# Kernel tuning notes

Measured on AMD Instinct MI355X. Metric: run time of the kernel, lower is better.

Reference implementation:

```python
"""Hybrid latent-token backbone for a diffusion / flow-matching generator (DEPTH interleaved layers).

Inputs:  x (BATCH, SEQ, D_MODEL) noisy latent tokens on a raster grid of width GRID_W,
         c (BATCH, D_MODEL) per-sample conditioning vector,
         ctx (BATCH, CTX_LEN, D_MODEL) context tokens (un-noised prefix of the same trunk),
         c_ctx (D_MODEL,) learned constant conditioning vector for context tokens,
         plus all layer parameters.
Output:  latent stream (BATCH, SEQ, D_MODEL).

Layer i: [half-step SwiGLU] -> [token mixer (i mod 2): 0 = bidirectional HGRN2, 1 = chunked spatial-gating MLP]
         -> [half-step SwiGLU]; every sub-layer is adaLN-modulated and post-normalised with DeepNorm:
         x <- LayerNorm(alpha * x + gate * sublayer(x * (1 + scale) + shift)).
"""
import jax, jax.numpy as jnp
from jax import lax

D_MODEL = 1024
BATCH = 32
SEQ = 2048
DEPTH = 2

GRID_W = 64
CTX_LEN = 256
N_MIXERS = 2
N_HGRN = (DEPTH + N_MIXERS - 1) // N_MIXERS
N_CMLP = DEPTH // N_MIXERS
HG_HEADS = 8
HG_DK = D_MODEL // HG_HEADS
HG_DV = D_MODEL // HG_HEADS
HG_CHUNK = 64
CM_CHUNK = 128
CM_GROUPS = 8
CM_INNER = 3 * D_MODEL
FFN_HIDDEN = ((8 * D_MODEL // 3 + 127) // 128) * 128
DN_ALPHA = (2 * DEPTH) ** 0.25
DN_BETA = (8 * DEPTH) ** -0.25
LN_EPS = 1e-5
RMS_EPS = 1e-6
N_MOD = 9


def layer_norm(x, g, b):
    xf = x.astype(jnp.float32)
    mu = jnp.mean(xf, axis=-1, keepdims=True)
    var = jnp.mean(jnp.square(xf - mu), axis=-1, keepdims=True)
    return ((xf - mu) * lax.rsqrt(var + LN_EPS) * g + b).astype(x.dtype)


def modulation(cond, w_mod, b_mod):
    m = jax.nn.silu(cond) @ w_mod + b_mod
    return m.reshape(m.shape[:-1] + (N_MOD, D_MODEL))


def modulate(x, m, k):
    return x * (1 + m[..., 3 * k + 1, :]) + m[..., 3 * k, :]


def post_norm_update(x, y, m, k, g, b):
    return layer_norm(DN_ALPHA * x + m[..., 3 * k + 2, :] * y, g, b)


def swiglu(h, w_in, w_out):
    gate, up = jnp.split(h @ w_in, 2, axis=-1)
    return (jax.nn.silu(gate) * up) @ w_out


def macaron_half_ffn(x, m, k, w_in, w_out, g, b):
    return post_norm_update(x, 0.5 * swiglu(modulate(x, m, k), w_in, w_out), m, k, g, b)


def gla_chunkwise(q, k, v, logf, s0):
    """Per-channel gated linear recurrence S_t = diag(f_t) S_{t-1} + k_t v_t^T, o_t = S_t^T q_t.
    q, k, logf: (B, H, L, dk); v: (B, H, L, dv); s0: (B, H, dk, dv). Chunkwise form, float32."""
    bsz, nh, length, dk = q.shape
    dv = v.shape[-1]
    n = length // HG_CHUNK

    def blocks(t):
        return t.reshape(bsz, nh, n, HG_CHUNK, t.shape[-1]).transpose(2, 0, 1, 3, 4)

    q, k, v, logf = blocks(q), blocks(k), blocks(v), blocks(logf)
    b = jnp.cumsum(logf, axis=-2)
    b_last = b[..., -1:, :]
    q_in = q * jnp.exp(b)
    k_in = k * jnp.exp(-b)
    k_out = k * jnp.exp(b_last - b)
    lower = jnp.tril(jnp.ones((HG_CHUNK, HG_CHUNK), dtype=bool))
    scores = jnp.where(lower, jnp.einsum('nbhtd,nbhsd->nbhts', q_in, k_in), 0.0)
    o_intra = jnp.einsum('nbhts,nbhse->nbhte', scores, v)
    kv_chunk = jnp.einsum('nbhsd,nbhse->nbhde', k_out, v)
    decay_chunk = jnp.exp(b_last[..., 0, :])

    def step(state, xs):
        q_c, dec_c, kv_c = xs
        o_c = jnp.einsum('bhtd,bhde->bhte', q_c, state)
        return dec_c[..., None] * state + kv_c, o_c

    s_final, o_inter = lax.scan(step, s0, (q_in, decay_chunk, kv_chunk))
    o = (o_intra + o_inter).transpose(1, 2, 0, 3, 4).reshape(bsz, nh, length, dv)
    return o, s_final


def hgrn2_project(h, w_in, lb):
    bsz, length, _ = h.shape
    p = (h @ w_in).astype(jnp.float32)
    p = p.reshape(bsz, length, 5, HG_HEADS, HG_DK).transpose(2, 0, 3, 1, 4)
    q = jax.nn.silu(p[0])
    i = p[1]
    lbb = lb[:, None]
    f = lbb + (1 - lbb) * jax.nn.sigmoid(p[2:4])
    return q, i, 1 - f, jnp.log(f), p[4]


def hgrn2_readout(o, g, norm_w, w_out):
    bsz, nh, length, dv = o.shape
    o = o * lax.rsqrt(jnp.mean(o * o, axis=-1, keepdims=True) + RMS_EPS) * norm_w
    o = o * jax.nn.silu(g)
    return o.transpose(0, 2, 1, 3).reshape(bsz, length, nh * dv).astype(w_out.dtype) @ w_out


def hgrn2_mixer(hx, hc, w_in, lb, norm_w, w_out, ctx_out):
    """Bidirectional HGRN2. Context: own forward + backward scans from zero state.
    Latent: each direction starts from that direction's final context state."""
    qx, ix, kx, lfx, gx = hgrn2_project(hx, w_in, lb)
    qc, ic, kc, lfc, gc = hgrn2_project(hc, w_in, lb)
    s0 = jnp.zeros((hc.shape[0], HG_HEADS, HG_DK, HG_DV), jnp.float32)
    rev = lambda t: jnp.flip(t, axis=2)
    oc_f, sc_f = gla_chunkwise(qc, kc[0], ic, lfc[0], s0)
    oc_b, sc_b = gla_chunkwise(rev(qc), rev(kc[1]), rev(ic), rev(lfc[1]), s0)
    ox_f, _ = gla_chunkwise(qx, kx[0], ix, lfx[0], sc_f)
    ox_b, _ = gla_chunkwise(rev(qx), rev(kx[1]), rev(ix), rev(lfx[1]), sc_b)
    yx = hgrn2_readout(ox_f + rev(ox_b), gx, norm_w, w_out)
    yc = hgrn2_readout(oc_f + rev(oc_b), gc, norm_w, w_out) if ctx_out else None
    return yx, yc


def chunk_mlp(h, n_chunks, w_in, v_g, v_b, w_s, b_s, w_out):
    """gMLP spatial gating inside chunks of CM_CHUNK positions, full (bidirectional) W_s per group.
    h: (B, L, D); w_s: (G, C, C); b_s: (G, C)."""
    bsz, length, _ = h.shape
    u, v = jnp.split(jax.nn.gelu(h @ w_in), 2, axis=-1)
    v = layer_norm(v, v_g, v_b)
    v = v.reshape(bsz, n_chunks, CM_CHUNK, CM_GROUPS, CM_INNER // CM_GROUPS)
    v = jnp.einsum('gts,bnsgc->bntgc', w_s, v) + b_s.T[None, None, :, :, None]
    return (u * v.reshape(bsz, length, CM_INNER)) @ w_out


def setup_inputs(seed: int = 0) -> dict:
    key = jax.random.key(seed)
    ks = jax.random.split(key, 24)
    nrm = lambda k, shape, s: jax.random.normal(k, shape, jnp.float32) * s
    d = D_MODEL
    return {
        "x": nrm(ks[0], (BATCH, SEQ, d), 1.0),
        "c": nrm(ks[1], (BATCH, d), 1.0),
        "ctx": nrm(ks[2], (BATCH, CTX_LEN, d), 1.0),
        "c_ctx": nrm(ks[3], (d,), 1.0),
        "mod_w": nrm(ks[4], (DEPTH, d, N_MOD * d), 0.5 * d ** -0.5),
        "mod_b": nrm(ks[5], (DEPTH, N_MOD * d), 0.02),
        "ln_g": 1.0 + nrm(ks[6], (DEPTH, 3, d), 0.02),
        "ln_b": nrm(ks[7], (DEPTH, 3, d), 0.02),
        "ffn_w_in": nrm(ks[8], (DEPTH, 2, d, 2 * FFN_HIDDEN), d ** -0.5),
        "ffn_w_out": nrm(ks[9], (DEPTH, 2, FFN_HIDDEN, d), DN_BETA * FFN_HIDDEN ** -0.5),
        "hg_w_in": nrm(ks[10], (N_HGRN, d, 5 * d), d ** -0.5),
        "hg_lower_bounds": nrm(ks[11], (2, DEPTH + 1, d), 0.1),
        "hg_norm_w": 1.0 + nrm(ks[12], (N_HGRN, HG_DV), 0.02),
        "hg_w_out": nrm(ks[13], (N_HGRN, d, d), DN_BETA * d ** -0.5),
        "cm_w_in": nrm(ks[14], (N_CMLP, d, 2 * CM_INNER), d ** -0.5),
        "cm_v_g": 1.0 + nrm(ks[15], (N_CMLP, CM_INNER), 0.02),
        "cm_v_b": nrm(ks[16], (N_CMLP, CM_INNER), 0.02),
        "cm_w_s": nrm(ks[17], (N_CMLP, CM_GROUPS, CM_CHUNK, CM_CHUNK), CM_CHUNK ** -0.5),
        "cm_b_s": 1.0 + nrm(ks[18], (N_CMLP, CM_GROUPS, CM_CHUNK), 0.02),
        "cm_w_out": nrm(ks[19], (N_CMLP, CM_INNER, d), DN_BETA * CM_INNER ** -0.5),
    }


def reference(x, c, ctx, c_ctx, mod_w, mod_b, ln_g, ln_b, ffn_w_in, ffn_w_out,
              hg_w_in, hg_lower_bounds, hg_norm_w, hg_w_out,
              cm_w_in, cm_v_g, cm_v_b, cm_w_s, cm_b_s, cm_w_out):
    rows = x.shape[1] // GRID_W
    n_lat_chunks = rows // (CM_CHUNK // GRID_W)
    n_ctx_chunks = ctx.shape[1] // CM_CHUNK
    lb_all = jnp.cumsum(jax.nn.softmax(hg_lower_bounds.astype(jnp.float32), axis=1), axis=1)
    for i in range(DEPTH):
        last = i == DEPTH - 1
        kind = i % N_MIXERS
        j = i // N_MIXERS
        ctx_needed = (not last) or kind == 0
        mx = modulation(c, mod_w[i], mod_b[i])[:, None]
        x = macaron_half_ffn(x, mx, 0, ffn_w_in[i, 0], ffn_w_out[i, 0], ln_g[i, 0], ln_b[i, 0])
        if ctx_needed:
            mc = modulation(c_ctx, mod_w[i], mod_b[i])
            ctx = macaron_half_ffn(ctx, mc, 0, ffn_w_in[i, 0], ffn_w_out[i, 0], ln_g[i, 0], ln_b[i, 0])
        hx = modulate(x, mx, 1)
        if kind == 0:
            lb = lb_all[:, i].reshape(2, HG_HEADS, 1, HG_DK)
            yx, yc = hgrn2_mixer(hx, modulate(ctx, mc, 1), hg_w_in[j], lb, hg_norm_w[j], hg_w_out[j],
                                 ctx_out=not last)
        else:
            yx = chunk_mlp(hx, n_lat_chunks, cm_w_in[j], cm_v_g[j], cm_v_b[j], cm_w_s[j], cm_b_s[j], cm_w_out[j])
            yc = None if last else chunk_mlp(modulate(ctx, mc, 1), n_ctx_chunks, cm_w_in[j], cm_v_g[j],
                                             cm_v_b[j], cm_w_s[j], cm_b_s[j], cm_w_out[j])
        x = post_norm_update(x, yx, mx, 1, ln_g[i, 1], ln_b[i, 1])
        x = macaron_half_ffn(x, mx, 2, ffn_w_in[i, 1], ffn_w_out[i, 1], ln_g[i, 2], ln_b[i, 2])
        if not last:
            ctx = post_norm_update(ctx, yc, mc, 1, ln_g[i, 1], ln_b[i, 1])
            ctx = macaron_half_ffn(ctx, mc, 2, ffn_w_in[i, 1], ffn_w_out[i, 1], ln_g[i, 2], ln_b[i, 2])
    return x
```

## Files before the change

### kernel.hip

```cpp
#include <hip/hip_runtime.h>
#include <hip/hip_cooperative_groups.h>
#include <cstdio>
#include <cstdint>
namespace cg = cooperative_groups;

#define LAS __attribute__((address_space(3)))
typedef unsigned short bf16_t;
typedef short bf16x8 __attribute__((ext_vector_type(8)));
typedef float f32x4 __attribute__((ext_vector_type(4)));
typedef float f32x2 __attribute__((ext_vector_type(2)));
typedef unsigned u32x4 __attribute__((ext_vector_type(4)));
typedef unsigned u32x2 __attribute__((ext_vector_type(2)));

constexpr int D = 1024, NB = 32, SEQ = 2048, CTXL = 256;
constexpr int MX = NB * SEQ;
constexpr int MC = NB * CTXL;
constexpr int MT = MX + MC;
constexpr int FH = 2816, HG5 = 5 * D, CMI = 3072, NMOD = 9;
constexpr float DN_ALPHA = 1.41421356237309515f;
constexpr float LN_EPS = 1e-5f, RMS_EPS = 1e-6f;
constexpr int LDS_BYTES = 149504;
constexpr int NTHREADS = 512;

constexpr size_t WS_MOD = 0;
constexpr size_t WS_LB = WS_MOD + (size_t)2 * 33 * 9216 * 4;
constexpr size_t WS_FIN = WS_LB + 2 * 1024 * 4;
constexpr size_t WS_FOUT = WS_FIN + (size_t)4 * 5632 * 1024 * 2;
constexpr size_t WS_HIN = WS_FOUT + (size_t)4 * 1024 * 2816 * 2;
constexpr size_t WS_HOUT = WS_HIN + (size_t)5120 * 1024 * 2;
constexpr size_t WS_CIN = WS_HOUT + (size_t)1024 * 1024 * 2;
constexpr size_t WS_COUT = WS_CIN + (size_t)6144 * 1024 * 2;
constexpr size_t WS_A0 = WS_COUT + (size_t)1024 * 3072 * 2;
constexpr size_t WS_BIG = WS_A0 + (size_t)MT * 1024 * 2;
constexpr size_t WS_END = WS_BIG + (size_t)MX * 6144 * 2;

struct Params {
    const float* in[20];
    float* out;
    unsigned char* ws;
    int ph_lo, ph_hi;
};

__device__ __forceinline__ unsigned cvt_pk_bf16(float lo, float hi) { unsigned r; asm volatile("v_cvt_pk_bf16_f32 %0, %1, %2" : "=v"(r) : "v"(lo), "v"(hi)); return r; }
__device__ __forceinline__ int opaque_tid() { int t = threadIdx.x; asm volatile("" : "+v"(t)); return t; }
__device__ __forceinline__ float bf_lo(unsigned u) { return __uint_as_float(u << 16); }
__device__ __forceinline__ float bf_hi(unsigned u) { return __uint_as_float(u & 0xffff0000u); }
__device__ __forceinline__ float wave_sum(float v) {
#pragma unroll
    for (int o = 1; o < 64; o <<= 1) v += __shfl_xor(v, o);
    return v;
}
__device__ __forceinline__ float sigmoid_f(float x) { return __builtin_amdgcn_rcpf(1.f + __expf(-x)); }
__device__ __forceinline__ float silu_f(float x) { return x * sigmoid_f(x); }
__device__ __forceinline__ float gelu_tanh_f(float x) { const float u = 0.7978845608028654f * (x + 0.044715f * x * x * x); return x * sigmoid_f(2.f * u); }

namespace pg8 {
constexpr int BM = 256, BK = 64, HALF = 128, HTB = HALF * BK * 2, STAGE_BYTES = 8 * HTB, NXCD = 8, WGM = 8;
__host__ __device__ __forceinline__ int lds_byte(int r, int c) { const int st = (r >> 4) * 2 + (c >> 5), rr = r & 15, cc = c & 31, ob = rr * 64 + cc * 2; return st * 1024 + (ob ^ (((ob >> 9) & 1) << 5)); }
__host__ __device__ __forceinline__ void stage_rc(int b, int& R, int& C) { const int st = b / 1024, sb = b % 1024, swz = sb ^ (((sb >> 9) & 1) << 5); R = (st >> 1) * 16 + swz / 64; C = (st & 1) * 32 + (swz % 64) / 2; }
__host__ __device__ __forceinline__ int perm32(int rho) { const int n = rho >> 4, i = rho & 15; return 8 * (i >> 2) + 4 * n + (i & 3); }

struct Unit { int pm, pn; };
struct Gemm { const bf16_t* A; int lda; const bf16_t* Bt; int M, N, K; };

struct StaticOrder {
    int nM, nN, nwg, G, c;
    __device__ void init(int M, int N, int G_, int c_) { nM = M / BM; nN = N / BM; nwg = nM * nN; G = G_; c = c_; }
    __device__ bool next(int i, Unit& u) const {
        const long L = (long)i * G + c; if (L >= nwg) return false;
        int wgid = (int)L; { const int q = nwg / NXCD, r = nwg % NXCD, xcd = wgid % NXCD, off = wgid / NXCD; wgid = (xcd < r ? xcd * (q + 1) : r * (q + 1) + (xcd - r) * q) + off; }
        const int nig = WGM * nN, gid = wgid / nig, fm = gid * WGM, gsz = (nM - fm) < WGM ? (nM - fm) : WGM;
        u.pm = fm + ((wgid % nig) % gsz); u.pn = (wgid % nig) / gsz; return true;
    }
};

template <int MODE> struct Epi {
    bf16_t* O; int ldo; const float* lb;
    __device__ __forceinline__ void operator()(const f32x4 (&acc)[2][2][4][2], const Unit& u, int wr, int wc, int fr, int fq) const {
        const int row0 = u.pm * BM + wr * 64 + fr;
        if constexpr (MODE == 1) {
            const int col0 = u.pn * 128 + wc * 32 + 8 * fq;
#pragma unroll
            for (int ai = 0; ai < 2; ++ai)
#pragma unroll
                for (int m = 0; m < 4; ++m) {
                    const f32x4 g0 = acc[ai][0][m][0], g1 = acc[ai][0][m][1], u0 = acc[ai][1][m][0], u1 = acc[ai][1][m][1];
                    u32x4 o;
                    o.x = cvt_pk_bf16(silu_f(g0[0]) * u0[0], silu_f(g0[1]) * u0[1]);
                    o.y = cvt_pk_bf16(silu_f(g0[2]) * u0[2], silu_f(g0[3]) * u0[3]);
                    o.z = cvt_pk_bf16(silu_f(g1[0]) * u1[0], silu_f(g1[1]) * u1[1]);
                    o.w = cvt_pk_bf16(silu_f(g1[2]) * u1[2], silu_f(g1[3]) * u1[3]);
                    *(u32x4*)(O + (size_t)(row0 + ai * HALF + m * 16) * ldo + col0) = o;
                    __builtin_amdgcn_sched_barrier(0);
                }
        } else {
            const int seg = u.pn >> 2;
#pragma unroll
            for (int bj = 0; bj < 2; ++bj) {
                const int col0 = u.pn * BM + bj * HALF + wc * 32 + 8 * fq;
                f32x4 l0 = {0.f, 0.f, 0.f, 0.f}, l1 = {0.f, 0.f, 0.f, 0.f};
                if (MODE == 2 && (seg == 2 || seg == 3)) { const float* lp = lb + (seg - 2) * 1024 + (col0 & 1023); l0 = *(const f32x4*)lp; l1 = *(const f32x4*)(lp + 4); }
#pragma unroll
                for (int ai = 0; ai < 2; ++ai)
#pragma unroll
                    for (int m = 0; m < 4; ++m) {
                        f32x4 v0 = acc[ai][bj][m][0], v1 = acc[ai][bj][m][1];
                        if constexpr (MODE == 3) {
#pragma unroll
                            for (int i = 0; i < 4; ++i) { v0[i] = gelu_tanh_f(v0[i]); v1[i] = gelu_tanh_f(v1[i]); }
                        }
                        if constexpr (MODE == 2) {
                            if (seg == 0 || seg == 4) {
#pragma unroll
                                for (int i = 0; i < 4; ++i) { v0[i] = silu_f(v0[i]); v1[i] = silu_f(v1[i]); }
                            } else if (seg >= 2) {
// ... 93 lines not shown
#pragma unroll
                    for (int n = 0; n < 2; ++n) acc[a][b][m][n] = (f32x4){0.f, 0.f, 0.f, 0.f};
        cur = nxt; cA = nA; cB = nB; ++ui;
    }
    PG8_WAIT_V(0);
    if (wr == 0) PG8_BAR;
    PG8_BAR;
#undef PG8_SA
#undef PG8_SB
#undef PG8_STAGE
#undef PG8_LDA
#undef PG8_LDB
#undef PG8_MMA
#undef PG8_WAIT_V
#undef PG8_WAIT_L
#undef PG8_BAR
#undef PG8_SCHED
}
}

template <int MODE>
__device__ __forceinline__ void run_gemm(LAS unsigned char* lds, const bf16_t* A, int lda, const bf16_t* Bt, int M, int N, int K, bf16_t* O, int ldo, const float* lb) {
    pg8::Gemm g{A, lda, Bt, M, N, K};
    pg8::StaticOrder S; S.init(M, N, gridDim.x, blockIdx.x);
    pg8::Epi<MODE> E{O, ldo, lb};
    pg8::gemm_phase(lds, g, S, E);
}

__device__ __forceinline__ void p0_mod_item(const Params& p, LAS unsigned char* lds, int item) {
    const int tid = opaque_tid();
    const int layer = item / 144, cgp = item % 144, col0 = cgp * 64;
    const float* c = p.in[1]; const float* cctx = p.in[3];
    const float* W = p.in[4] + (size_t)layer * 1024 * 9216; const float* bias = p.in[5] + (size_t)layer * 9216;
    float* mout = (float*)(p.ws + WS_MOD) + (size_t)layer * 33 * 9216;
    LAS float* S = (LAS float*)lds;
    __syncthreads();
    for (int i = tid; i < 33 * 1024; i += NTHREADS) { const int r = i >> 10, k = i & 1023; const float v = r < 32 ? c[r * 1024 + k] : cctx[k]; S[i] = silu_f(v); }
    __syncthreads();
    const int col = tid & 63, ks = tid >> 6;
    float acc[33];
#pragma unroll
    for (int r = 0; r < 33; ++r) acc[r] = 0.f;
    for (int k4 = 0; k4 < 32; ++k4) {
        const int k = ks * 128 + k4 * 4;
        const float w0 = W[(size_t)(k + 0) * 9216 + col0 + col], w1 = W[(size_t)(k + 1) * 9216 + col0 + col], w2 = W[(size_t)(k + 2) * 9216 + col0 + col], w3 = W[(size_t)(k + 3) * 9216 + col0 + col];
#pragma unroll
        for (int r = 0; r < 33; ++r) { const f32x4 s4 = *(const LAS f32x4*)(S + r * 1024 + k); acc[r] += w0 * s4[0] + w1 * s4[1] + w2 * s4[2] + w3 * s4[3]; }
    }
    __syncthreads();
    LAS float* red = (LAS float*)lds;
#pragma unroll
    for (int r = 0; r < 33; ++r) red[(ks * 33 + r) * 64 + col] = acc[r];
    __syncthreads();
    for (int i = tid; i < 33 * 64; i += NTHREADS) {
        const int r = i >> 6, cc = i & 63; float s = 0.f;
#pragma unroll
        for (int q = 0; q < 8; ++q) s += red[(q * 33 + r) * 64 + cc];
        mout[(size_t)r * 9216 + col0 + cc] = s + bias[col0 + cc];
    }
    __syncthreads();
}

__device__ __forceinline__ void p0_transpose_item(const float* W, int K, int N, bf16_t* WT, int k0, int n0, int drow0, LAS float* scr, int lane) {
#pragma unroll 8
    for (int i = 0; i < 32; ++i) { const int kk = 2 * i + (lane >> 5); scr[kk * 33 + (lane & 31)] = W[(size_t)(k0 + kk) * N + n0 + (lane & 31)]; }
    asm volatile("s_waitcnt lgkmcnt(0)" ::: "memory");
    const int c = lane & 7;
#pragma unroll
    for (int j = 0; j < 4; ++j) { const int n = (lane >> 3) + 8 * j; const LAS float* s = scr + (8 * c) * 33 + n;
        u32x4 o; o.x = cvt_pk_bf16(s[0 * 33], s[1 * 33]); o.y = cvt_pk_bf16(s[2 * 33], s[3 * 33]); o.z = cvt_pk_bf16(s[4 * 33], s[5 * 33]); o.w = cvt_pk_bf16(s[6 * 33], s[7 * 33]);
        *(u32x4*)(WT + (size_t)(drow0 + n) * K + k0 + 8 * c) = o; }
    asm volatile("s_waitcnt lgkmcnt(0)" ::: "memory");
}

__device__ __forceinline__ void phase0(const Params& p, LAS unsigned char* lds) {
    const int tid = opaque_tid(), wid = tid >> 6, lane = tid & 63;
    if (blockIdx.x == gridDim.x - 1) {
        const float* lbp = p.in[11]; float* lbo = (float*)(p.ws + WS_LB);
        for (int i = tid; i < 2048; i += NTHREADS) { const int dir = i >> 10, col = i & 1023;
            const float l0 = lbp[(dir * 3 + 0) * 1024 + col], l1 = lbp[(dir * 3 + 1) * 1024 + col], l2 = lbp[(dir * 3 + 2) * 1024 + col];
            const float mx = fmaxf(l0, fmaxf(l1, l2)); const float e0 = __expf(l0 - mx), e1 = __expf(l1 - mx), e2 = __expf(l2 - mx);
            lbo[i] = e0 / (e0 + e1 + e2); }
    }
    for (int it = blockIdx.x; it < 288; it += gridDim.x) p0_mod_item(p, lds, it);
    __syncthreads();
    LAS float* scr = (LAS float*)lds + wid * (64 * 33);
    const int gw = blockIdx.x * 8 + wid, nw = gridDim.x * 8;
    for (int mi = 0; mi < 12; ++mi) {
        const float* W; bf16_t* WT; int K, N, mode = 0;
        if (mi < 4) { W = p.in[8] + (size_t)mi * 1024 * 5632; WT = (bf16_t*)(p.ws + WS_FIN) + (size_t)mi * 5632 * 1024; K = 1024; N = 5632; mode = 1; }
        else if (mi < 8) { W = p.in[9] + (size_t)(mi - 4) * 2816 * 1024; WT = (bf16_t*)(p.ws + WS_FOUT) + (size_t)(mi - 4) * 1024 * 2816; K = 2816; N = 1024; }
        else if (mi == 8) { W = p.in[10]; WT = (bf16_t*)(p.ws + WS_HIN); K = 1024; N = 5120; }
        else if (mi == 9) { W = p.in[13]; WT = (bf16_t*)(p.ws + WS_HOUT); K = 1024; N = 1024; }
        else if (mi == 10) { W = p.in[14]; WT = (bf16_t*)(p.ws + WS_CIN); K = 1024; N = 6144; }
        else { W = p.in[19]; WT = (bf16_t*)(p.ws + WS_COUT); K = 3072; N = 1024; }
        const int nblk = N / 32, nitems = (K / 64) * nblk;
        for (int it = gw; it < nitems; it += nw) {
            const int kb = it / nblk, nb = it % nblk, n0 = nb * 32;
            int drow0 = n0;
            if (mode == 1) { const int j = n0 < FH ? n0 : n0 - FH; drow0 = 256 * (j >> 7) + (n0 < FH ? 0 : 128) + (j & 127); }
            p0_transpose_item(W, K, N, WT, kb * 64, n0, drow0, scr, lane);
        }
    }
}

struct RowArgs {
    const float* xs_x; const float* xs_c; int nrows;
    const bf16_t* y; float ysc; const float* m; int k; const float* g; const float* b;
    float* xd; bf16_t* hd; const float* m2; int k2;
};
__device__ __forceinline__ void row_phase(const RowArgs& a) {
    const int tid0 = opaque_tid(); const int wid = tid0 >> 6, lane = tid0 & 63;
    for (int row = blockIdx.x * 8 + wid; row < a.nrows; row += gridDim.x * 8) {
        const int mrow = row < MX ? (row >> 11) : 32;
        const float* xr = row < MX ? a.xs_x + (size_t)row * D : a.xs_c + (size_t)(row - MX) * D;
        f32x4 v[4];
#pragma unroll
        for (int j = 0; j < 4; ++j) v[j] = *(const f32x4*)(xr + j * 256 + lane * 4);
        if (a.y) {
            const float* gp = a.m + (size_t)mrow * 9216 + (3 * a.k + 2) * 1024;
            float s = 0.f;
#pragma unroll
            for (int j = 0; j < 4; ++j) {
                const u32x2 yy = *(const u32x2*)(a.y + (size_t)row * D + j * 256 + lane * 4);
                const f32x4 gt = *(const f32x4*)(gp + j * 256 + lane * 4);
                v[j][0] = DN_ALPHA * v[j][0] + gt[0] * a.ysc * bf_lo(yy.x); v[j][1] = DN_ALPHA * v[j][1] + gt[1] * a.ysc * bf_hi(yy.x);
                v[j][2] = DN_ALPHA * v[j][2] + gt[2] * a.ysc * bf_lo(yy.y); v[j][3] = DN_ALPHA * v[j][3] + gt[3] * a.ysc * bf_hi(yy.y);
                s += (v[j][0] + v[j][1]) + (v[j][2] + v[j][3]);
            }
            const float mean = wave_sum(s) * (1.f / D); float s2 = 0.f;
#pragma unroll
            for (int j = 0; j < 4; ++j) { v[j] = v[j] - mean; s2 += (v[j][0] * v[j][0] + v[j][1] * v[j][1]) + (v[j][2] * v[j][2] + v[j][3] * v[j][3]); }
            const float rstd = __builtin_amdgcn_rsqf(wave_sum(s2) * (1.f / D) + LN_EPS);
#pragma unroll
            for (int j = 0; j < 4; ++j) { const f32x4 gg = *(const f32x4*)(a.g + j * 256 + lane * 4), bb = *(const f32x4*)(a.b + j * 256 + lane * 4); v[j] = v[j] * rstd * gg + bb; }
            if (a.xd && row < MX) {
#pragma unroll
                for (int j = 0; j < 4; ++j) *(f32x4*)(a.xd + (size_t)row * D + j * 256 + lane * 4) = v[j];
            }
        }
        if (a.hd) {
            const float* shp = a.m2 + (size_t)mrow * 9216 + (3 * a.k2) * 1024; const float* scp = shp + 1024;
#pragma unroll
            for (int j = 0; j < 4; ++j) {
                const f32x4 sh = *(const f32x4*)(shp + j * 256 + lane * 4), sc = *(const f32x4*)(scp + j * 256 + lane * 4);
                const f32x4 h = v[j] * (sc + 1.f) + sh;
                u32x2 o; o.x = cvt_pk_bf16(h[0], h[1]); o.y = cvt_pk_bf16(h[2], h[3]);
                *(u32x2*)(a.hd + (size_t)row * D + j * 256 + lane * 4) = o;
            }
        }
    }
}

constexpr int GLA_DIRB = 74240;
__device__ __forceinline__ void gla_phase(const Params& p, LAS unsigned char* lds) {
    const int tid = opaque_tid(), dir = tid >> 8, tl = tid & 255, w = tl >> 6, lane = tl & 63, fr = lane & 15, fq = lane >> 4;
    const int cp = lane, qt = w;
    bf16_t* P = (bf16_t*)(p.ws + WS_BIG); bf16_t* R = (bf16_t*)(p.ws + WS_A0);
    const float* normw = p.in[12];
    LAS unsigned char* base = lds + dir * GLA_DIRB;
    LAS bf16_t* Qin = (LAS bf16_t*)base;
    LAS bf16_t* Kin = (LAS bf16_t*)(base + 17408);
    LAS bf16_t* Sc = Kin;
    LAS bf16_t* KinT = (LAS bf16_t*)(base + 34816);
    LAS bf16_t* VT = (LAS bf16_t*)(base + 53248);
    LAS float* tot = (LAS float*)(base + 71680);
// ... 110 lines not shown
                for (int n = 0; n < 2; ++n)
#pragma unroll
                    for (int tt = 0; tt < 4; ++tt) oacc[n][tt] = (f32x4){0.f, 0.f, 0.f, 0.f};
#pragma unroll
                for (int kk = 0; kk < 4; ++kk) {
                    bf16x8 sf[2];
#pragma unroll
                    for (int n = 0; n < 2; ++n) {
                        u32x4 pk; pk.x = cvt_pk_bf16(Sacc[2 * kk][n][0], Sacc[2 * kk][n][1]); pk.y = cvt_pk_bf16(Sacc[2 * kk][n][2], Sacc[2 * kk][n][3]);
                        pk.z = cvt_pk_bf16(Sacc[2 * kk + 1][n][0], Sacc[2 * kk + 1][n][1]); pk.w = cvt_pk_bf16(Sacc[2 * kk + 1][n][2], Sacc[2 * kk + 1][n][3]);
                        sf[n] = __builtin_bit_cast(bf16x8, pk);
                    }
#pragma unroll
                    for (int tt = 0; tt < 4; ++tt) {
                        const LAS bf16_t* qp = Qin + (16 * tt + fr) * 136 + 32 * kk + 4 * fq;
                        const u32x2 lo = *(const LAS u32x2*)qp, hi = *(const LAS u32x2*)(qp + 16);
                        const bf16x8 qfr = __builtin_bit_cast(bf16x8, ((u32x4){lo.x, lo.y, hi.x, hi.y}));
#pragma unroll
                        for (int n = 0; n < 2; ++n) oacc[n][tt] = __builtin_amdgcn_mfma_f32_16x16x32_bf16(sf[n], qfr, oacc[n][tt], 0, 0, 0);
                    }
                }
                __builtin_amdgcn_sched_barrier(0);
#pragma unroll
                for (int tt = 0; tt < 4; ++tt)
#pragma unroll
                    for (int ks = 0; ks < 2; ++ks) {
                        if (ks == 1 && tt < 2) continue;
                        const bf16x8 scf = *(const LAS bf16x8*)(Sc + (16 * tt + fr) * 72 + 32 * ks + 8 * fq);
#pragma unroll
                        for (int n = 0; n < 2; ++n) oacc[n][tt] = __builtin_amdgcn_mfma_f32_16x16x32_bf16(vfrag[n][ks], scf, oacc[n][tt], 0, 0, 0);
                    }
                __builtin_amdgcn_sched_barrier(0);
#pragma unroll
                for (int tt = 0; tt < 4; ++tt) {
                    bf16_t* op = P + chunk_row(ci, 16 * tt + fr) * HG5 + (2 + dir) * 1024 + h * 128 + 32 * w + 4 * fq;
#pragma unroll
                    for (int n = 0; n < 2; ++n) { u32x2 o; o.x = cvt_pk_bf16(oacc[n][tt][0], oacc[n][tt][1]); o.y = cvt_pk_bf16(oacc[n][tt][2], oacc[n][tt][3]); *(u32x2*)(op + 16 * n) = o; }
                }
            }
            __builtin_amdgcn_sched_barrier(0);
#pragma unroll
            for (int m = 0; m < 8; ++m) {
#pragma unroll
                for (int ks = 0; ks < 2; ++ks) { const bf16x8 kf = *(const LAS bf16x8*)(KinT + (16 * m + fr) * 72 + 32 * ks + 8 * fq);
#pragma unroll
                    for (int n = 0; n < 2; ++n) Sacc[m][n] = __builtin_amdgcn_mfma_f32_16x16x32_bf16(kf, vfrag[n][ks], Sacc[m][n], 0, 0, 0); }
                const f32x4 dv = *(const LAS f32x4*)(dec + 16 * m + 4 * fq);
                Sacc[m][0] *= dv; Sacc[m][1] *= dv;
            }
            __syncthreads();
        }
        __threadfence(); __syncthreads(); __threadfence();
        {
            const int wid = tid >> 6, lane = tid & 63, sub = lane >> 4, l16 = lane & 15;
            const f32x4 w0 = *(const f32x4*)(normw + 8 * l16), w1 = *(const f32x4*)(normw + 8 * l16 + 4);
#pragma unroll 4
            for (int it = 0; it < 64; ++it) {
                const int t = it * 32 + wid * 4 + sub; const size_t row = (size_t)b * SEQ + t;
                const bf16_t* rp = P + row * HG5 + h * 128 + 8 * l16;
                const u32x4 of = *(const u32x4*)(rp + 2048), ob = *(const u32x4*)(rp + 3072), gg = *(const u32x4*)(rp + 4096);
                float o[8];
                o[0] = bf_lo(of.x) + bf_lo(ob.x); o[1] = bf_hi(of.x) + bf_hi(ob.x); o[2] = bf_lo(of.y) + bf_lo(ob.y); o[3] = bf_hi(of.y) + bf_hi(ob.y);
                o[4] = bf_lo(of.z) + bf_lo(ob.z); o[5] = bf_hi(of.z) + bf_hi(ob.z); o[6] = bf_lo(of.w) + bf_lo(ob.w); o[7] = bf_hi(of.w) + bf_hi(ob.w);
                float ss = 0.f;
#pragma unroll
                for (int i = 0; i < 8; ++i) ss += o[i] * o[i];
                ss += __shfl_xor(ss, 1); ss += __shfl_xor(ss, 2); ss += __shfl_xor(ss, 4); ss += __shfl_xor(ss, 8);
                const float rs = __builtin_amdgcn_rsqf(ss * (1.f / 128.f) + RMS_EPS);
                u32x4 r;
                r.x = cvt_pk_bf16(o[0] * rs * w0[0] * bf_lo(gg.x), o[1] * rs * w0[1] * bf_hi(gg.x));
                r.y = cvt_pk_bf16(o[2] * rs * w0[2] * bf_lo(gg.y), o[3] * rs * w0[3] * bf_hi(gg.y));
                r.z = cvt_pk_bf16(o[4] * rs * w1[0] * bf_lo(gg.z), o[5] * rs * w1[1] * bf_hi(gg.z));
                r.w = cvt_pk_bf16(o[6] * rs * w1[2] * bf_lo(gg.w), o[7] * rs * w1[3] * bf_hi(gg.w));
                *(u32x4*)(R + row * D + h * 128 + 8 * l16) = r;
            }
        }
        __syncthreads();
    }
}

__device__ __forceinline__ void cm_gate_phase(const Params& p, LAS unsigned char* lds) {
    const int tid = opaque_tid(), wid = tid >> 6, lane = tid & 63, fr = lane & 15, fq = lane >> 4;
    bf16_t* UV = (bf16_t*)(p.ws + WS_BIG);
    const float* vg = p.in[15]; const float* vb = p.in[16]; const float* ws_ = p.in[17]; const float* bs = p.in[18];
    LAS bf16_t* Wl = (LAS bf16_t*)lds; LAS bf16_t* Vl = (LAS bf16_t*)(lds + 34816); LAS float* st = (LAS float*)(lds + 34816 + 100352);
    for (int ch = blockIdx.x; ch < MX / 128; ch += gridDim.x) {
        const size_t row0 = (size_t)ch * 128;
        __syncthreads();
        for (int rr = 0; rr < 16; ++rr) {
            const int r = wid * 16 + rr; const bf16_t* vp = UV + (row0 + r) * 6144 + 3072;
            u32x4 x[6]; float s = 0.f;
#pragma unroll
            for (int i = 0; i < 6; ++i) { x[i] = *(const u32x4*)(vp + (i * 64 + lane) * 8);
                s += (bf_lo(x[i].x) + bf_hi(x[i].x)) + (bf_lo(x[i].y) + bf_hi(x[i].y)) + (bf_lo(x[i].z) + bf_hi(x[i].z)) + (bf_lo(x[i].w) + bf_hi(x[i].w)); }
            const float mean = wave_sum(s) * (1.f / 3072.f); float s2 = 0.f;
#pragma unroll
            for (int i = 0; i < 6; ++i) { float d;
                d = bf_lo(x[i].x) - mean; s2 += d * d; d = bf_hi(x[i].x) - mean; s2 += d * d; d = bf_lo(x[i].y) - mean; s2 += d * d; d = bf_hi(x[i].y) - mean; s2 += d * d;
                d = bf_lo(x[i].z) - mean; s2 += d * d; d = bf_hi(x[i].z) - mean; s2 += d * d; d = bf_lo(x[i].w) - mean; s2 += d * d; d = bf_hi(x[i].w) - mean; s2 += d * d; }
            const float rstd = __builtin_amdgcn_rsqf(wave_sum(s2) * (1.f / 3072.f) + LN_EPS);
            if (lane == 0) { st[2 * r] = mean; st[2 * r + 1] = rstd; }
        }
        for (int g = 0; g < 8; ++g) {
            __syncthreads();
#pragma unroll
            for (int i = 0; i < 8; ++i) { const int idx = tid + NTHREADS * i, r = idx >> 5, c4 = idx & 31;
                const f32x4 w = *(const f32x4*)(ws_ + (size_t)g * 16384 + r * 128 + c4 * 4);
                u32x2 o; o.x = cvt_pk_bf16(w[0], w[1]); o.y = cvt_pk_bf16(w[2], w[3]);
                *(LAS u32x2*)(Wl + r * 136 + c4 * 4) = o; }
#pragma unroll 4
            for (int i = 0; i < 12; ++i) { const int task = tid + NTHREADS * i, s = task / 48, c8 = task % 48;
                const u32x4 x = *(const u32x4*)(UV + (row0 + s) * 6144 + 3072 + g * 384 + c8 * 8);
                const float mean = st[2 * s], rstd = st[2 * s + 1];
                const float* gp = vg + g * 384 + c8 * 8; const float* bp = vb + g * 384 + c8 * 8;
                const f32x4 g0 = *(const f32x4*)gp, g1 = *(const f32x4*)(gp + 4), b0 = *(const f32x4*)bp, b1 = *(const f32x4*)(bp + 4);
                u32x4 o;
                o.x = cvt_pk_bf16((bf_lo(x.x) - mean) * rstd * g0[0] + b0[0], (bf_hi(x.x) - mean) * rstd * g0[1] + b0[1]);
                o.y = cvt_pk_bf16((bf_lo(x.y) - mean) * rstd * g0[2] + b0[2], (bf_hi(x.y) - mean) * rstd * g0[3] + b0[3]);
                o.z = cvt_pk_bf16((bf_lo(x.z) - mean) * rstd * g1[0] + b1[0], (bf_hi(x.z) - mean) * rstd * g1[1] + b1[1]);
                o.w = cvt_pk_bf16((bf_lo(x.w) - mean) * rstd * g1[2] + b1[2], (bf_hi(x.w) - mean) * rstd * g1[3] + b1[3]);
                *(LAS u32x4*)(Vl + s * 392 + c8 * 8) = o; }
            __syncthreads();
            f32x4 acc[3][8];
#pragma unroll
            for (int n = 0; n < 3; ++n)
#pragma unroll
                for (int m = 0; m < 8; ++m) acc[n][m] = (f32x4){0.f, 0.f, 0.f, 0.f};
#pragma unroll 1
            for (int ks = 0; ks < 4; ++ks) {
                bf16x8 af[3];
#pragma unroll
                for (int n = 0; n < 3; ++n) {
                    const LAS bf16_t* vp = Vl + (32 * ks + 8 * fq) * 392 + wid * 48 + n * 16 + fr;
#pragma unroll
                    for (int i = 0; i < 8; ++i) af[n][i] = (short)vp[i * 392];
                }
#pragma unroll
                for (int m = 0; m < 8; ++m) {
                    const bf16x8 bfrag = *(const LAS bf16x8*)(Wl + (16 * m + fr) * 136 + 32 * ks + 8 * fq);
#pragma unroll
                    for (int n = 0; n < 3; ++n) acc[n][m] = __builtin_amdgcn_mfma_f32_16x16x32_bf16(af[n], bfrag, acc[n][m], 0, 0, 0);
                }
            }
#pragma unroll
            for (int m = 0; m < 8; ++m) {
                const int t = 16 * m + fr; const float bias = bs[g * 128 + t];
#pragma unroll
                for (int n = 0; n < 3; ++n) {
                    bf16_t* up = UV + (row0 + t) * 6144 + g * 384 + wid * 48 + n * 16 + 4 * fq;
                    const u32x2 uu = *(const u32x2*)up;
                    u32x2 o; o.x = cvt_pk_bf16(bf_lo(uu.x) * (acc[n][m][0] + bias), bf_hi(uu.x) * (acc[n][m][1] + bias));
                    o.y = cvt_pk_bf16(bf_lo(uu.y) * (acc[n][m][2] + bias), bf_hi(uu.y) * (acc[n][m][3] + bias));
                    *(u32x2*)up = o;
                }
                __builtin_amdgcn_sched_barrier(0);
            }
        }
    }
}

#ifndef EN_MASK
#define EN_MASK 255
#endif
constexpr int EN = EN_MASK;
__global__ void __launch_bounds__(NTHREADS, 2) fwd_megakernel(Params p) {
    extern __shared__ __attribute__((aligned(16))) unsigned char lds_raw[];
    LAS unsigned char* lds = (LAS unsigned char*)lds_raw;
    cg::grid_group grid = cg::this_grid();
    const float* x_in = p.in[0]; const float* ctx_in = p.in[2];
    const float* mod0 = (const float*)(p.ws + WS_MOD); const float* mod1 = mod0 + (size_t)33 * 9216;
    const float* lbv = (const float*)(p.ws + WS_LB);
    const float* ln_g = p.in[6]; const float* ln_b = p.in[7];
    bf16_t* A0 = (bf16_t*)(p.ws + WS_A0); bf16_t* BIG = (bf16_t*)(p.ws + WS_BIG);
    const bf16_t* FIN = (const bf16_t*)(p.ws + WS_FIN); const bf16_t* FOUT = (const bf16_t*)(p.ws + WS_FOUT);
    const bf16_t* HIN = (const bf16_t*)(p.ws + WS_HIN); const bf16_t* HOUT = (const bf16_t*)(p.ws + WS_HOUT);
    const bf16_t* CIN = (const bf16_t*)(p.ws + WS_CIN); const bf16_t* COUT = (const bf16_t*)(p.ws + WS_COUT);
    const size_t FIN_SZ = (size_t)5632 * 1024, FOUT_SZ = (size_t)1024 * 2816;
    for (int ph = p.ph_lo; ph < p.ph_hi; ++ph) {
        int kind;
        switch (ph) {
        case 0: kind = 0; break;
        case 1: case 4: case 8: case 11: case 14: case 18: case 21: kind = 1; break;
        case 2: case 9: case 12: case 19: kind = 2; break;
        case 3: case 7: case 10: case 13: case 17: case 20: kind = 3; break;
        case 5: kind = 4; break;
        case 6: kind = 5; break;
        case 15: kind = 6; break;
        default: kind = 7; break;
        }
        if (kind == 0) { if (EN & 1) phase0(p, lds); }
        else if (kind == 1) {
            RowArgs a;
            a.xs_x = p.out; a.xs_c = nullptr; a.nrows = MX; a.y = A0; a.ysc = 0.5f; a.xd = p.out; a.hd = A0;
            if (ph == 1) { a.xs_x = x_in; a.xs_c = ctx_in; a.nrows = MT; a.y = nullptr; a.m = mod0; a.k = 0; a.g = ln_g; a.b = ln_b; a.m2 = mod0; a.k2 = 0; }
            else if (ph == 4) { a.xs_x = x_in; a.xs_c = ctx_in; a.nrows = MT; a.m = mod0; a.k = 0; a.g = ln_g + 0 * D; a.b = ln_b + 0 * D; a.m2 = mod0; a.k2 = 1; }
            else if (ph == 8) { a.y = BIG; a.ysc = 1.f; a.m = mod0; a.k = 1; a.g = ln_g + 1 * D; a.b = ln_b + 1 * D; a.m2 = mod0; a.k2 = 2; }
            else if (ph == 11) { a.m = mod0; a.k = 2; a.g = ln_g + 2 * D; a.b = ln_b + 2 * D; a.m2 = mod1; a.k2 = 0; }
            else if (ph == 14) { a.m = mod1; a.k = 0; a.g = ln_g + 3 * D; a.b = ln_b + 3 * D; a.m2 = mod1; a.k2 = 1; }
            else if (ph == 18) { a.ysc = 1.f; a.m = mod1; a.k = 1; a.g = ln_g + 4 * D; a.b = ln_b + 4 * D; a.m2 = mod1; a.k2 = 2; }
            else { a.m = mod1; a.k = 2; a.g = ln_g + 5 * D; a.b = ln_b + 5 * D; a.hd = nullptr; a.m2 = mod1; a.k2 = 0; }
            if (EN & 2) row_phase(a);
        } else if (kind == 2) {
            const int wi = ph == 2 ? 0 : (ph == 9 ? 1 : (ph == 12 ? 2 : 3));
            if (EN & 4) run_gemm<1>(lds, A0, D, FIN + wi * FIN_SZ, ph == 2 ? MT : MX, 2 * FH, D, BIG, FH, nullptr);
        } else if (kind == 3) {
            const bf16_t* A = BIG; int lda = FH, M = MX, K = FH; const bf16_t* Bt; bf16_t* O = A0;
            if (ph == 3) { Bt = FOUT; M = MT; }
            else if (ph == 7) { A = A0; lda = D; K = D; Bt = HOUT; O = BIG; }
            else if (ph == 10) Bt = FOUT + 1 * FOUT_SZ;
            else if (ph == 13) Bt = FOUT + 2 * FOUT_SZ;
            else if (ph == 17) { lda = 2 * CMI; K = CMI; Bt = COUT; }
            else Bt = FOUT + 3 * FOUT_SZ;
            if (EN & 8) run_gemm<0>(lds, A, lda, Bt, M, D, K, O, D, nullptr);
        } else if (kind == 4) { if (EN & 16) run_gemm<2>(lds, A0, D, HIN, MT, HG5, D, BIG, HG5, lbv); }
        else if (kind == 5) { if (EN & 32) gla_phase(p, lds); }
        else if (kind == 6) { if (EN & 64) run_gemm<3>(lds, A0, D, CIN, MX, 2 * CMI, D, BIG, 2 * CMI, nullptr); }
        else { if (EN & 128) cm_gate_phase(p, lds); }
        if (ph + 1 < p.ph_hi) grid.sync();
    }
}

extern "C" void kernel_launch(void* const* d_in, const int* in_sizes, int n_in, void* d_out, int out_size, void* d_ws, size_t ws_size, hipStream_t stream) {
    static int grid_blocks = 0;
    if (grid_blocks == 0) {
        if (n_in != 20 || out_size != MX * D || ws_size < WS_END) { fprintf(stderr, "kernel_launch: unexpected shapes (n_in %d out %d ws %zu need %zu)\n", n_in, out_size, ws_size, (size_t)WS_END); grid_blocks = -1; return; }
        int dev = 0, cus = 0, per_cu = 0;
        hipGetDevice(&dev);
        hipDeviceGetAttribute(&cus, hipDeviceAttributeMultiprocessorCount, dev);
        if (hipFuncSetAttribute((const void*)fwd_megakernel, hipFuncAttributeMaxDynamicSharedMemorySize, LDS_BYTES) != hipSuccess) { fprintf(stderr, "kernel_launch: hipFuncSetAttribute failed\n"); grid_blocks = -1; return; }
        if (hipOccupancyMaxActiveBlocksPerMultiprocessor(&per_cu, (const void*)fwd_megakernel, NTHREADS, LDS_BYTES) != hipSuccess || per_cu < 1) { fprintf(stderr, "kernel_launch: occupancy query says %d\n", per_cu); per_cu = 1; }
        (void)hipGetLastError();
        grid_blocks = cus * 1;
    }
    if (grid_blocks < 0) return;
    Params p{};
    for (int i = 0; i < 20; ++i) p.in[i] = (const float*)d_in[i];
    p.out = (float*)d_out; p.ws = (unsigned char*)d_ws; p.ph_lo = 0; p.ph_hi = 22;
    void* args[] = {&p};
// ... 4 lines not shown
```

Measured before the change: 9.742 ms.

## Restructure chunk-MLP spatial gating phase loads and pre-convert gate weights to bf16

Converts the spatial-gating weight matrices to bf16 once in phase 0 and stores them in a new workspace slot, so the gating phase copies bf16 tiles instead of converting fp32 on every chunk. The LayerNorm statistics pass now handles two rows at a time for more memory-level parallelism. The normalized-V staging is rewritten so each wave loads 8 rows ahead before converting, and bias values are cached in LDS. The U operand for the output gating is prefetched into registers before the MFMA loop so global latency overlaps compute. The cost is higher register pressure, which could lower occupancy.

```diff
diff --git a/kernel.hip b/kernel.hip
--- a/kernel.hip
+++ b/kernel.hip
@@ -30,7 +30,8 @@
 constexpr size_t WS_HOUT = WS_HIN + (size_t)5120 * 1024 * 2;
 constexpr size_t WS_CIN = WS_HOUT + (size_t)1024 * 1024 * 2;
 constexpr size_t WS_COUT = WS_CIN + (size_t)6144 * 1024 * 2;
-constexpr size_t WS_A0 = WS_COUT + (size_t)1024 * 3072 * 2;
+constexpr size_t WS_WSB = WS_COUT + (size_t)1024 * 3072 * 2;
+constexpr size_t WS_A0 = WS_WSB + (size_t)8 * 128 * 128 * 2;
 constexpr size_t WS_BIG = WS_A0 + (size_t)MT * 1024 * 2;
 constexpr size_t WS_END = WS_BIG + (size_t)MX * 6144 * 2;
 
@@ -290,6 +291,10 @@
             const float mx = fmaxf(l0, fmaxf(l1, l2)); const float e0 = __expf(l0 - mx), e1 = __expf(l1 - mx), e2 = __expf(l2 - mx);
             lbo[i] = e0 / (e0 + e1 + e2); }
     }
+    if (blockIdx.x == gridDim.x - 2) {
+        const float* wsp = p.in[17]; bf16_t* wsb = (bf16_t*)(p.ws + WS_WSB);
+        for (int i = tid; i < 8 * 128 * 128 / 4; i += NTHREADS) { const f32x4 w = *(const f32x4*)(wsp + 4 * i); u32x2 o; o.x = cvt_pk_bf16(w[0], w[1]); o.y = cvt_pk_bf16(w[2], w[3]); *(u32x2*)(wsb + 4 * i) = o; }
+    }
     for (int it = blockIdx.x; it < 288; it += gridDim.x) p0_mod_item(p, lds, it);
     __syncthreads();
     LAS float* scr = (LAS float*)lds + wid * (64 * 33);
@@ -566,45 +571,70 @@
 __device__ __forceinline__ void cm_gate_phase(const Params& p, LAS unsigned char* lds) {
     const int tid = opaque_tid(), wid = tid >> 6, lane = tid & 63, fr = lane & 15, fq = lane >> 4;
     bf16_t* UV = (bf16_t*)(p.ws + WS_BIG);
-    const float* vg = p.in[15]; const float* vb = p.in[16]; const float* ws_ = p.in[17]; const float* bs = p.in[18];
-    LAS bf16_t* Wl = (LAS bf16_t*)lds; LAS bf16_t* Vl = (LAS bf16_t*)(lds + 34816); LAS float* st = (LAS float*)(lds + 34816 + 100352);
+    const float* vg = p.in[15]; const float* vb = p.in[16]; const float* bs = p.in[18];
+    const bf16_t* WSB = (const bf16_t*)(p.ws + WS_WSB);
+    LAS bf16_t* Wl = (LAS bf16_t*)lds; LAS bf16_t* Vl = (LAS bf16_t*)(lds + 34816); LAS float* st = (LAS float*)(lds + 34816 + 100352); LAS float* bl = st + 256;
+    const int c8 = lane < 48 ? lane : 47;
     for (int ch = blockIdx.x; ch < MX / 128; ch += gridDim.x) {
         const size_t row0 = (size_t)ch * 128;
         __syncthreads();
-        for (int rr = 0; rr < 16; ++rr) {
-            const int r = wid * 16 + rr; const bf16_t* vp = UV + (row0 + r) * 6144 + 3072;
-            u32x4 x[6]; float s = 0.f;
-#pragma unroll
-            for (int i = 0; i < 6; ++i) { x[i] = *(const u32x4*)(vp + (i * 64 + lane) * 8);
-                s += (bf_lo(x[i].x) + bf_hi(x[i].x)) + (bf_lo(x[i].y) + bf_hi(x[i].y)) + (bf_lo(x[i].z) + bf_hi(x[i].z)) + (bf_lo(x[i].w) + bf_hi(x[i].w)); }
-            const float mean = wave_sum(s) * (1.f / 3072.f); float s2 = 0.f;
-#pragma unroll
-            for (int i = 0; i < 6; ++i) { float d;
-                d = bf_lo(x[i].x) - mean; s2 += d * d; d = bf_hi(x[i].x) - mean; s2 += d * d; d = bf_lo(x[i].y) - mean; s2 += d * d; d = bf_hi(x[i].y) - mean; s2 += d * d;
-                d = bf_lo(x[i].z) - mean; s2 += d * d; d = bf_hi(x[i].z) - mean; s2 += d * d; d = bf_lo(x[i].w) - mean; s2 += d * d; d = bf_hi(x[i].w) - mean; s2 += d * d; }
-            const float rstd = __builtin_amdgcn_rsqf(wave_sum(s2) * (1.f / 3072.f) + LN_EPS);
-            if (lane == 0) { st[2 * r] = mean; st[2 * r + 1] = rstd; }
+        for (int rr = 0; rr < 8; ++rr) {
+            const int r = wid * 16 + 2 * rr; const bf16_t* vp = UV + (row0 + r) * 6144 + 3072;
+            u32x4 x[2][6]; float s[2] = {0.f, 0.f};
+#pragma unroll
+            for (int q = 0; q < 2; ++q)
+#pragma unroll
+                for (int i = 0; i < 6; ++i) x[q][i] = *(const u32x4*)(vp + (size_t)q * 6144 + (i * 64 + lane) * 8);
+#pragma unroll
+            for (int q = 0; q < 2; ++q)
+#pragma unroll
+                for (int i = 0; i < 6; ++i) s[q] += (bf_lo(x[q][i].x) + bf_hi(x[q][i].x)) + (bf_lo(x[q][i].y) + bf_hi(x[q][i].y)) + (bf_lo(x[q][i].z) + bf_hi(x[q][i].z)) + (bf_lo(x[q][i].w) + bf_hi(x[q][i].w));
+            float mean[2], s2[2] = {0.f, 0.f};
+#pragma unroll
+            for (int q = 0; q < 2; ++q) mean[q] = wave_sum(s[q]) * (1.f / 3072.f);
+#pragma unroll
+            for (int q = 0; q < 2; ++q)
+#pragma unroll
+                for (int i = 0; i < 6; ++i) { float d;
+                    d = bf_lo(x[q][i].x) - mean[q]; s2[q] += d * d; d = bf_hi(x[q][i].x) - mean[q]; s2[q] += d * d; d = bf_lo(x[q][i].y) - mean[q]; s2[q] += d * d; d = bf_hi(x[q][i].y) - mean[q]; s2[q] += d * d;
+                    d = bf_lo(x[q][i].z) - mean[q]; s2[q] += d * d; d = bf_hi(x[q][i].z) - mean[q]; s2[q] += d * d; d = bf_lo(x[q][i].w) - mean[q]; s2[q] += d * d; d = bf_hi(x[q][i].w) - mean[q]; s2[q] += d * d; }
+#pragma unroll
+            for (int q = 0; q < 2; ++q) { const float rstd = __builtin_amdgcn_rsqf(wave_sum(s2[q]) * (1.f / 3072.f) + LN_EPS); if (lane == 0) { st[2 * (r + q)] = mean[q]; st[2 * (r + q) + 1] = rstd; } }
         }
         for (int g = 0; g < 8; ++g) {
             __syncthreads();
 #pragma unroll
-            for (int i = 0; i < 8; ++i) { const int idx = tid + NTHREADS * i, r = idx >> 5, c4 = idx & 31;
-                const f32x4 w = *(const f32x4*)(ws_ + (size_t)g * 16384 + r * 128 + c4 * 4);
-                u32x2 o; o.x = cvt_pk_bf16(w[0], w[1]); o.y = cvt_pk_bf16(w[2], w[3]);
-                *(LAS u32x2*)(Wl + r * 136 + c4 * 4) = o; }
-#pragma unroll 4
-            for (int i = 0; i < 12; ++i) { const int task = tid + NTHREADS * i, s = task / 48, c8 = task % 48;
-                const u32x4 x = *(const u32x4*)(UV + (row0 + s) * 6144 + 3072 + g * 384 + c8 * 8);
-                const float mean = st[2 * s], rstd = st[2 * s + 1];
+            for (int i = 0; i < 4; ++i) { const int idx = tid + NTHREADS * i, r = idx >> 4, cc = idx & 15;
+                *(LAS u32x4*)(Wl + r * 136 + cc * 8) = *(const u32x4*)(WSB + (size_t)g * 16384 + r * 128 + cc * 8); }
+            if (tid < 128) bl[tid] = bs[g * 128 + tid];
+            {
                 const float* gp = vg + g * 384 + c8 * 8; const float* bp = vb + g * 384 + c8 * 8;
                 const f32x4 g0 = *(const f32x4*)gp, g1 = *(const f32x4*)(gp + 4), b0 = *(const f32x4*)bp, b1 = *(const f32x4*)(bp + 4);
-                u32x4 o;
-                o.x = cvt_pk_bf16((bf_lo(x.x) - mean) * rstd * g0[0] + b0[0], (bf_hi(x.x) - mean) * rstd * g0[1] + b0[1]);
-                o.y = cvt_pk_bf16((bf_lo(x.y) - mean) * rstd * g0[2] + b0[2], (bf_hi(x.y) - mean) * rstd * g0[3] + b0[3]);
-                o.z = cvt_pk_bf16((bf_lo(x.z) - mean) * rstd * g1[0] + b1[0], (bf_hi(x.z) - mean) * rstd * g1[1] + b1[1]);
-                o.w = cvt_pk_bf16((bf_lo(x.w) - mean) * rstd * g1[2] + b1[2], (bf_hi(x.w) - mean) * rstd * g1[3] + b1[3]);
-                *(LAS u32x4*)(Vl + s * 392 + c8 * 8) = o; }
+                const bf16_t* xp = UV + (row0 + wid) * 6144 + 3072 + g * 384 + c8 * 8;
+#pragma unroll
+                for (int hb = 0; hb < 2; ++hb) {
+                    u32x4 xv[8];
+#pragma unroll
+                    for (int i = 0; i < 8; ++i) { xv[i] = *(const u32x4*)xp; xp += 8 * 6144; asm volatile("" : "+v"(xp)); }
+#pragma unroll
+                    for (int i = 0; i < 8; ++i) { const int sr = wid + 8 * (8 * hb + i);
+                        const f32x2 ms = *(const LAS f32x2*)(st + 2 * sr); const float mean = ms[0], rstd = ms[1]; const u32x4 x = xv[i];
+                        u32x4 o;
+                        o.x = cvt_pk_bf16((bf_lo(x.x) - mean) * rstd * g0[0] + b0[0], (bf_hi(x.x) - mean) * rstd * g0[1] + b0[1]);
+                        o.y = cvt_pk_bf16((bf_lo(x.y) - mean) * rstd * g0[2] + b0[2], (bf_hi(x.y) - mean) * rstd * g0[3] + b0[3]);
+                        o.z = cvt_pk_bf16((bf_lo(x.z) - mean) * rstd * g1[0] + b1[0], (bf_hi(x.z) - mean) * rstd * g1[1] + b1[1]);
+                        o.w = cvt_pk_bf16((bf_lo(x.w) - mean) * rstd * g1[2] + b1[2], (bf_hi(x.w) - mean) * rstd * g1[3] + b1[3]);
+                        if (lane < 48) *(LAS u32x4*)(Vl + sr * 392 + c8 * 8) = o; }
+                }
+            }
             __syncthreads();
+            u32x2 uu[8][3];
+            { const bf16_t* up = UV + (row0 + fr) * 6144 + g * 384 + wid * 48 + 4 * fq;
+#pragma unroll
+            for (int m = 0; m < 8; ++m) {
+#pragma unroll
+                for (int n = 0; n < 3; ++n) uu[m][n] = *(const u32x2*)(up + n * 16);
+                up += 16 * 6144; asm volatile("" : "+v"(up)); } }
             f32x4 acc[3][8];
 #pragma unroll
             for (int n = 0; n < 3; ++n)
@@ -624,20 +654,21 @@
                     const bf16x8 bfrag = *(const LAS bf16x8*)(Wl + (16 * m + fr) * 136 + 32 * ks + 8 * fq);
 #pragma unroll
                     for (int n = 0; n < 3; ++n) acc[n][m] = __builtin_amdgcn_mfma_f32_16x16x32_bf16(af[n], bfrag, acc[n][m], 0, 0, 0);
-                }
-            }
+                    if (m & 1) __builtin_amdgcn_sched_barrier(0);
+                }
+            }
+            bf16_t* zp = UV + (row0 + fr) * 6144 + g * 384 + wid * 48 + 4 * fq;
 #pragma unroll
             for (int m = 0; m < 8; ++m) {
-                const int t = 16 * m + fr; const float bias = bs[g * 128 + t];
+                const float bias = bl[16 * m + fr];
 #pragma unroll
                 for (int n = 0; n < 3; ++n) {
-                    bf16_t* up = UV + (row0 + t) * 6144 + g * 384 + wid * 48 + n * 16 + 4 * fq;
-                    const u32x2 uu = *(const u32x2*)up;
-                    u32x2 o; o.x = cvt_pk_bf16(bf_lo(uu.x) * (acc[n][m][0] + bias), bf_hi(uu.x) * (acc[n][m][1] + bias));
-                    o.y = cvt_pk_bf16(bf_lo(uu.y) * (acc[n][m][2] + bias), bf_hi(uu.y) * (acc[n][m][3] + bias));
-                    *(u32x2*)up = o;
-                }
-                __builtin_amdgcn_sched_barrier(0);
+                    const u32x2 u2 = uu[m][n];
+                    u32x2 o; o.x = cvt_pk_bf16(bf_lo(u2.x) * (acc[n][m][0] + bias), bf_hi(u2.x) * (acc[n][m][1] + bias));
+                    o.y = cvt_pk_bf16(bf_lo(u2.y) * (acc[n][m][2] + bias), bf_hi(u2.y) * (acc[n][m][3] + bias));
+                    *(u32x2*)(zp + n * 16) = o;
+                }
+                zp += 16 * 6144; asm volatile("" : "+v"(zp));
             }
         }
     }
```

Result: no change. 9.602 ms (-1.4%).
